# Kernel optimization log

Hardware: AMD Instinct MI355X
Metric: run time of the kernel (lower is better)

## Reference

```python
"""Hybrid bidirectional encoder trunk (DEPTH layers) applied to two request batches with shared weights.

Each layer: pre-RMSNorm -> ONE combined input projection whose columns are partitioned into
[q | k | v | ssm-input | attention-gate | ssm-gate]. Branch A is a bidirectional S5-style MIMO
complex-diagonal state-space layer (32 groups of 16 channels, 64-dim complex state per group,
ZOH discretisation, associative scan forward and backward, sum of the two directions, + D*u, then
GELU and a GLU that projects to D_MODEL). Branch B is bidirectional grouped-query attention (16 q /
4 kv heads, head_dim 64) with per-head RMS-normalised q/k and 2-D axial rotary positions over the
token grid (row = t // GRID_W, col = t % GRID_W), swept in 128-query blocks, then projected to
D_MODEL. Branches are merged by per-channel sigmoid gates computed from the normalised input, then
one output projection adds to the residual. Then pre-RMSNorm squared-ReLU MLP (4*D_MODEL).

Inputs:  x_prompt (BATCH, SEQ, D_MODEL), x_sample (DEC_BATCH, DEC_SEQ, D_MODEL), weights stacked
         with a leading DEPTH axis.
Outputs: (y_prompt (BATCH, SEQ, D_MODEL), y_sample (DEC_BATCH, DEC_SEQ, D_MODEL)).
"""
import math
import jax, jax.numpy as jnp
from jax import lax

D_MODEL = 1024
BATCH = 16
SEQ = 4096
DEPTH = 2
DEC_BATCH = 2
DEC_SEQ = 8192

GRID_W = 64
N_Q_HEADS = 16
N_KV_HEADS = 4
HEAD_DIM = 64
Q_BLOCK = 128
ROPE_THETA = 10000.0
AXIS_DIM = HEAD_DIM // 2
Q_WIDTH = N_Q_HEADS * HEAD_DIM
KV_WIDTH = N_KV_HEADS * HEAD_DIM
SSM_WIDTH = 512
SSM_GROUP = 16
N_SSM_GROUPS = SSM_WIDTH // SSM_GROUP
SSM_STATE = 64
N_DIRECTIONS = 2
STEP_MIN = 1e-3
STEP_MAX = 1e-1
D_FF = 4 * D_MODEL
EPS = 1e-6
IN_WIDTH = Q_WIDTH + 2 * KV_WIDTH + SSM_WIDTH + 2 * D_MODEL
SPLIT_POINTS = (
    Q_WIDTH,
    Q_WIDTH + KV_WIDTH,
    Q_WIDTH + 2 * KV_WIDTH,
    Q_WIDTH + 2 * KV_WIDTH + SSM_WIDTH,
    Q_WIDTH + 2 * KV_WIDTH + SSM_WIDTH + D_MODEL,
)


def rms_norm(x, gain):
    xf = x.astype(jnp.float32)
    xf = xf * lax.rsqrt(jnp.mean(xf * xf, axis=-1, keepdims=True) + EPS)
    return (xf * gain.astype(jnp.float32)).astype(x.dtype)


def axial_rope_tables(seq_len):
    """cos/sin of shape (L, HEAD_DIM//2): first AXIS_DIM//2 pairs use the row index,
    the remaining pairs use the column index."""
    rows = seq_len // GRID_W
    row_idx = jnp.broadcast_to(jnp.arange(rows)[:, None], (rows, GRID_W)).reshape(seq_len)
    col_idx = jnp.broadcast_to(jnp.arange(GRID_W)[None, :], (rows, GRID_W)).reshape(seq_len)
    inv_freq = ROPE_THETA ** (-jnp.arange(0, AXIS_DIM, 2, dtype=jnp.float32) / AXIS_DIM)
    ang_r = row_idx.astype(jnp.float32)[:, None] * inv_freq[None, :]
    ang_c = col_idx.astype(jnp.float32)[:, None] * inv_freq[None, :]
    ang = jnp.concatenate([ang_r, ang_c], axis=-1)
    return jnp.cos(ang), jnp.sin(ang)


def apply_axial_rope(x, cos, sin):
    xf = x.astype(jnp.float32).reshape(*x.shape[:-1], HEAD_DIM // 2, 2)
    x1, x2 = xf[..., 0], xf[..., 1]
    c = cos[:, None, :]
    s = sin[:, None, :]
    out = jnp.stack([x1 * c - x2 * s, x1 * s + x2 * c], axis=-1).reshape(x.shape)
    return out.astype(x.dtype)


def gqa_attention(q, k, v):
    """Bidirectional GQA swept over 128-query blocks.
    q (B, L, Hq, Dh), k/v (B, L, Hkv, Dh) -> (B, L, Hq*Dh)."""
    b, l = q.shape[0], q.shape[1]
    rep = N_Q_HEADS // N_KV_HEADS
    n_blocks = l // Q_BLOCK
    qb = q.reshape(b, n_blocks, Q_BLOCK, N_KV_HEADS, rep, HEAD_DIM).transpose(1, 0, 2, 3, 4, 5)
    scale = HEAD_DIM ** -0.5

    def block(q_blk):
        s = jnp.einsum("bqgrd,bkgd->bgrqk", q_blk, k,
                       preferred_element_type=jnp.float32) * scale
        p = jax.nn.softmax(s, axis=-1)
        return jnp.einsum("bgrqk,bkgd->bqgrd", p.astype(v.dtype), v)

    o = lax.map(block, qb)
    return o.transpose(1, 0, 2, 3, 4, 5).reshape(b, l, Q_WIDTH)


def _linear_recurrence(e1, e2):
    a1, x1 = e1
    a2, x2 = e2
    return a1 * a2, a2 * x1 + x2


def s5_bidirectional(u, lam_re, lam_im, log_step, b_re, b_im, c_re, c_im, d_skip):
    """u (B, L, SSM_WIDTH); direction-stacked params: lam (2, G, P), log_step (2, G),
    b (2, G, P, 16), c (2, G, 16, P); d_skip (SSM_WIDTH,). Returns (B, L, SSM_WIDTH)."""
    bsz, l, _ = u.shape
    uf = u.astype(jnp.float32).reshape(bsz, l, N_SSM_GROUPS, SSM_GROUP)
    lam = lax.complex(lam_re.astype(jnp.float32), lam_im.astype(jnp.float32))
    step = jnp.exp(log_step.astype(jnp.float32))
    lam_bar = jnp.exp(lam * step[..., None])
    b = lax.complex(b_re.astype(jnp.float32), b_im.astype(jnp.float32))
    b_bar = ((lam_bar - 1.0) / lam)[..., None] * b
    c = lax.complex(c_re.astype(jnp.float32), c_im.astype(jnp.float32))

    def one_sequence(useq):
        ucx = useq.astype(jnp.complex64)
        outs = []
        for direction, rev in ((0, False), (1, True)):
            bu = jnp.einsum("gpc,lgc->lgp", b_bar[direction], ucx)
            a = jnp.broadcast_to(lam_bar[direction], bu.shape)
            _, h = lax.associative_scan(_linear_recurrence, (a, bu), reverse=rev, axis=0)
            outs.append(jnp.einsum("gcp,lgp->lgc", c[direction], h).real)
        return outs[0] + outs[1]

    y = lax.map(one_sequence, uf)
    y = y + d_skip.astype(jnp.float32).reshape(N_SSM_GROUPS, SSM_GROUP) * uf
    return y.reshape(bsz, l, SSM_WIDTH).astype(u.dtype)


def encoder_layer(x, cos, sin, norm_mix, w_in, q_norm, k_norm, w_attn_proj,
                  lam_re, lam_im, log_step, b_re, b_im, c_re, c_im, d_skip,
                  w_glu_a, w_glu_b, w_out, norm_mlp, w_ff1, w_ff2):
    bsz, l, _ = x.shape
    xn = rms_norm(x, norm_mix)
    proj = xn @ w_in
    q, k, v, u, g_attn, g_ssm = jnp.split(proj, SPLIT_POINTS, axis=-1)

    q = rms_norm(q.reshape(bsz, l, N_Q_HEADS, HEAD_DIM), q_norm)
    k = rms_norm(k.reshape(bsz, l, N_KV_HEADS, HEAD_DIM), k_norm)
    q = apply_axial_rope(q, cos, sin)
    k = apply_axial_rope(k, cos, sin)
    v = v.reshape(bsz, l, N_KV_HEADS, HEAD_DIM)
    attn_out = gqa_attention(q, k, v) @ w_attn_proj

    y = jax.nn.gelu(s5_bidirectional(u, lam_re, lam_im, log_step, b_re, b_im, c_re, c_im, d_skip))
    ssm_out = (y @ w_glu_a) * jax.nn.sigmoid(y @ w_glu_b)

    merged = jax.nn.sigmoid(g_attn) * attn_out + jax.nn.sigmoid(g_ssm) * ssm_out
    x = x + merged @ w_out

    h = rms_norm(x, norm_mlp)
    x = x + jnp.square(jax.nn.relu(h @ w_ff1)) @ w_ff2
    return x


def setup_inputs(seed: int = 0) -> dict:
    key = jax.random.key(seed)
    ks = jax.random.split(key, 24)
    f32 = jnp.float32

    def normal(k, shape, scale):
        return jax.random.normal(k, shape, f32) * scale

    n_idx = jnp.arange(SSM_STATE, dtype=f32)
    lam_shape = (DEPTH, N_DIRECTIONS, N_SSM_GROUPS, SSM_STATE)
    return {
        "x_prompt": jax.random.normal(ks[0], (BATCH, SEQ, D_MODEL), f32),
        "x_sample": jax.random.normal(ks[1], (DEC_BATCH, DEC_SEQ, D_MODEL), f32),
        "norm_mix": 1.0 + normal(ks[2], (DEPTH, D_MODEL), 0.02),
        "w_in": normal(ks[3], (DEPTH, D_MODEL, IN_WIDTH), D_MODEL ** -0.5),
        "q_norm": 1.0 + normal(ks[4], (DEPTH, HEAD_DIM), 0.02),
        "k_norm": 1.0 + normal(ks[5], (DEPTH, HEAD_DIM), 0.02),
        "w_attn_proj": normal(ks[6], (DEPTH, Q_WIDTH, D_MODEL), Q_WIDTH ** -0.5),
        "ssm_lambda_re": -0.5 + normal(ks[7], lam_shape, 0.01),
        "ssm_lambda_im": math.pi * n_idx + normal(ks[8], lam_shape, 0.01),
        "ssm_log_step": jax.random.uniform(ks[9], (DEPTH, N_DIRECTIONS, N_SSM_GROUPS), f32,
                                           math.log(STEP_MIN), math.log(STEP_MAX)),
        "ssm_b_re": normal(ks[10], (DEPTH, N_DIRECTIONS, N_SSM_GROUPS, SSM_STATE, SSM_GROUP), SSM_GROUP ** -0.5),
        "ssm_b_im": normal(ks[11], (DEPTH, N_DIRECTIONS, N_SSM_GROUPS, SSM_STATE, SSM_GROUP), SSM_GROUP ** -0.5),
        "ssm_c_re": normal(ks[12], (DEPTH, N_DIRECTIONS, N_SSM_GROUPS, SSM_GROUP, SSM_STATE), SSM_STATE ** -0.5),
        "ssm_c_im": normal(ks[13], (DEPTH, N_DIRECTIONS, N_SSM_GROUPS, SSM_GROUP, SSM_STATE), SSM_STATE ** -0.5),
        "ssm_d": normal(ks[14], (DEPTH, SSM_WIDTH), 1.0),
        "w_glu_a": normal(ks[15], (DEPTH, SSM_WIDTH, D_MODEL), SSM_WIDTH ** -0.5),
        "w_glu_b": normal(ks[16], (DEPTH, SSM_WIDTH, D_MODEL), SSM_WIDTH ** -0.5),
        "w_out": normal(ks[17], (DEPTH, D_MODEL, D_MODEL), D_MODEL ** -0.5),
        "norm_mlp": 1.0 + normal(ks[18], (DEPTH, D_MODEL), 0.02),
        "w_ff1": normal(ks[19], (DEPTH, D_MODEL, D_FF), D_MODEL ** -0.5),
        "w_ff2": normal(ks[20], (DEPTH, D_FF, D_MODEL), D_FF ** -0.5),
    }


def reference(x_prompt, x_sample, norm_mix, w_in, q_norm, k_norm, w_attn_proj,
              ssm_lambda_re, ssm_lambda_im, ssm_log_step, ssm_b_re, ssm_b_im,
              ssm_c_re, ssm_c_im, ssm_d, w_glu_a, w_glu_b, w_out, norm_mlp, w_ff1, w_ff2):
    def trunk(x):
        cos, sin = axial_rope_tables(x.shape[1])
        for i in range(DEPTH):
            x = encoder_layer(
                x, cos, sin, norm_mix[i], w_in[i], q_norm[i], k_norm[i], w_attn_proj[i],
                ssm_lambda_re[i], ssm_lambda_im[i], ssm_log_step[i], ssm_b_re[i], ssm_b_im[i],
                ssm_c_re[i], ssm_c_im[i], ssm_d[i], w_glu_a[i], w_glu_b[i], w_out[i],
                norm_mlp[i], w_ff1[i], w_ff2[i])
        return x

    y_prompt = trunk(x_prompt)
    y_sample = trunk(x_sample)
    return (y_prompt, y_sample)
```

## Files before the change

kernel.hip:

```cpp
#include <hip/hip_runtime.h>
#include <hip/hip_cooperative_groups.h>
#include <cstdio>
namespace cg = cooperative_groups;

typedef unsigned short u16;
typedef __attribute__((ext_vector_type(8))) short bf16x8;
typedef __attribute__((ext_vector_type(4))) float f32x4;
typedef __attribute__((ext_vector_type(16))) float f32x16;
typedef __attribute__((ext_vector_type(4))) unsigned u32x4;
typedef __attribute__((ext_vector_type(2))) unsigned u32x2;
typedef __attribute__((ext_vector_type(2))) float f32x2;
typedef __attribute__((ext_vector_type(2))) __bf16 bf16v2;

#define DI __device__ __forceinline__
#ifndef PROBE_MASK
#define PROBE_MASK 0
#endif
#ifndef STAGGER_SLEEP
#define STAGGER_SLEEP 0
#endif
#ifndef N_LAUNCH_MODE
#define N_LAUNCH_MODE 1
#endif

// ... 391 lines not shown
DI const float* xrow(const P& p, int layer, int tok) {
  if (layer == 0) return tok < NTP ? p.in[0] + (size_t)tok * 1024 : p.in[1] + (size_t)(tok - NTP) * 1024;
  return p.out + (size_t)tok * 1024;
}
DI void phase_convert(const P& p, const float* __restrict__ src0, const float* __restrict__ src1) {
  const int TID = opaque_tid();
  const int lane = TID & 63, wave = TID >> 6;
  u16* XN = (u16*)(p.ws + WS_XN);
  float* SSQ = (float*)(p.ws + WS_SSQ);
  for (int tok = blockIdx.x * 8 + wave; tok < NT; tok += gridDim.x * 8) {
    const float* x = tok < NTP ? src0 + (size_t)tok * 1024 : src1 + (size_t)(tok - NTP) * 1024;
    float4 v[4];
    float ss = 0.f;
#pragma unroll
    for (int i = 0; i < 4; ++i) {
      v[i] = *(const float4*)(x + i * 256 + lane * 4);
      ss += v[i].x * v[i].x + v[i].y * v[i].y + v[i].z * v[i].z + v[i].w * v[i].w;
    }
#pragma unroll
    for (int o = 32; o >= 1; o >>= 1) ss += __shfl_xor(ss, o);
    if (lane < 4) SSQ[(size_t)lane * NT + tok] = lane == 0 ? ss : 0.f;
#pragma unroll
    for (int i = 0; i < 4; ++i) {
      u32x2 o;
      o[0] = pk2(v[i].x, v[i].y);
      o[1] = pk2(v[i].z, v[i].w);
      *(u32x2*)(XN + (size_t)tok * 1024 + i * 256 + lane * 4) = o;
    }
  }
}

DI void phase_scan(const P& p, int layer) {
  const int TID = opaque_tid();
  const int gtid = blockIdx.x * 512 + TID, nth = gridDim.x * 512;
  const float2* LP = (const float2*)(p.ws + WS_LPOW);
  for (int i = gtid; i < 18 * 4096; i += nth) {
    int pp = i & 63, dir = (i >> 6) & 1, g = (i >> 7) & 31, seq = i >> 12;
    int c0 = seq < 16 ? seq * 128 : 2048 + (seq - 16) * 256;
    int nc = seq < 16 ? 128 : 256;
    float2 a = LP[(size_t)(((layer * 2 + dir) * 32 + g) * 64 + pp) * 33 + 32];
    const float2* S = (const float2*)(p.ws + WS_S) + ((size_t)(g * NCH + c0) * 256 + dir * 128 + pp * 2) / 2;
    unsigned* H = (unsigned*)((u16*)(p.ws + WS_ASSM) + (size_t)(g * NCH + c0) * ASTR + 512 + dir * 128 + pp * 2);
    float hr = 0.f, hi = 0.f;
    for (int cb = 0; cb < nc; cb += 16) {
      float2 sv[16];
#pragma unroll
      for (int k = 0; k < 16; ++k) {
        const int c = dir == 0 ? cb + k : nc - 1 - cb - k;
        sv[k] = S[(size_t)c * 128];
      }
#pragma unroll
      for (int k = 0; k < 16; ++k) {
        const int c = dir == 0 ? cb + k : nc - 1 - cb - k;
        H[(size_t)c * (ASTR / 2)] = pk2(hr, hi);
        const float nr = a.x * hr - a.y * hi + sv[k].x;
        hi = a.x * hi + a.y * hr + sv[k].y;
        hr = nr;
      }
    }
  }
}

#define MFMA32(a, b, c) __builtin_amdgcn_mfma_f32_32x32x16_bf16((a), (b), (c), 0, 0, 0)
DI void attn_item(const P& pin, int layer, int seq_start, int L, int head, int qb) {
  const int TID = opaque_tid();
  struct { unsigned char* ws; } p;
  p.ws = pin.ws;
  asm volatile("" : "+s"(p.ws));
  extern __shared__ __attribute__((aligned(16))) unsigned char smem[];
  const u16* Q = (const u16*)(p.ws + WS_Q);
  const u16* KB = (const u16*)(p.ws + WS_K);
  const u16* VT = (const u16*)(p.ws + WS_VT);
  const int tid = TID, wave = tid >> 6, lane = tid & 63, r = lane & 31, h = lane >> 5;
  const int kvh = head >> 2;
  const int q0 = seq_start + qb * 512 + wave * 64;
  bf16x8 qf[2][4];
#pragma unroll
  for (int nt = 0; nt < 2; ++nt)
#pragma unroll
    for (int ds = 0; ds < 4; ++ds)
      qf[nt][ds] = gld<bf16x8>(Q + (size_t)(q0 + nt * 32 + r) * 1024 + head * 64 + ds * 16 + h * 8);
#pragma unroll
  for (int nt = 0; nt < 2; ++nt)
#pragma unroll
    for (int ds = 0; ds < 4; ++ds) asm volatile("" ::"v"(qf[nt][ds]));
  bool no_check;
  {
    float gq = fabsf(pin.in[4][layer * 64 + lane]), gk = fabsf(pin.in[5][layer * 64 + lane]);
#pragma unroll
    for (int o = 32; o >= 1; o >>= 1) { gq = fmaxf(gq, __shfl_xor(gq, o)); gk = fmaxf(gk, __shfl_xor(gk, o)); }
    no_check = __builtin_amdgcn_readfirstlane(11.5416f * 1.01f * gq * gk <= 15.5f ? 1 : 0) != 0;
  }
  const int srow = tid >> 3, spos = tid & 7, scc = spos ^ ((srow >> 1) & 7);
  const u16* kg = KB + ((size_t)kvh * NT + seq_start + srow) * 64 + scc * 8;
  const u16* vg = VT + (size_t)(kvh * 64 + srow) * NT + seq_start + scc * 8;
  unsigned char* ldst = smem + tid * 16;
  const int nkt = L >> 6;
  const int pr = ((r >> 4) * 16) + (((r >> 2) & 1) * 8) + (((r >> 3) & 1) * 4) + (r & 3);
  int koff[4];
#pragma unroll
  for (int ds = 0; ds < 4; ++ds) koff[ds] = pr * 128 + (((ds * 2 + h) ^ ((pr >> 1) & 7)) << 4);
  const int vxh = ((r >> 1) & 7) >> 1;
  const int vbase = 8192 + r * 128 + ((h ^ ((r >> 1) & 1)) << 4);

  f32x16 o[2][2];
#pragma unroll
  for (int a = 0; a < 2; ++a)
#pragma unroll
    for (int b = 0; b < 2; ++b)
#pragma unroll
      for (int j = 0; j < 16; ++j) o[a][b][j] = 0.f;
  float mrun[2] = {0.f, 0.f}, lrun[2] = {0.f, 0.f};


#define ATT_STAGE(T, B) do { GLDS(kg + (size_t)(T) * 128 * 64, ldst + (B) * 32768); GLDS(vg + (T) * 128, ldst + (B) * 32768 + 8192); \
    GLDS(kg + (size_t)(T) * 128 * 64 + 64 * 64, ldst + (B) * 32768 + 16384); GLDS(vg + (T) * 128 + 64, ldst + (B) * 32768 + 16384 + 8192); } while (0)
  const int nst = nkt >> 1;
  ATT_STAGE(0, 0);
  ATT_STAGE(1, 1);
  int bcur = 0;
  for (int st = 0; st < nst; ++st) {
    if (st + 1 < nst) { WAIT_V(4); } else { WAIT_V(0); }
    BAR;
    if (st + 2 < nst) {
      int bn = bcur + 2; if (bn >= 3) bn -= 3;
      ATT_STAGE(st + 2, bn);
    }
    const unsigned char* sbase = smem + bcur * 32768;
    auto qk = [&](const int hx, f32x16 (&sc)[2]) {
      const unsigned char* kb = sbase + (hx >> 1) * 16384 + (hx & 1) * 4096;
      bf16x8 kf[4];
#pragma unroll
      for (int ds = 0; ds < 4; ++ds) kf[ds] = *(const bf16x8*)(kb + koff[ds]);
      if (no_check) {
        f32x16 z16;
#pragma unroll
        for (int j = 0; j < 16; ++j) z16[j] = 0.f;
#pragma unroll
        for (int nt = 0; nt < 2; ++nt) sc[nt] = MFMA32(kf[0], qf[nt][0], z16);
      } else {
#pragma unroll
        for (int nt = 0; nt < 2; ++nt) {
#pragma unroll
          for (int j = 0; j < 16; ++j) sc[nt][j] = -mrun[nt];
          sc[nt] = MFMA32(kf[0], qf[nt][0], sc[nt]);
        }
      }
#pragma unroll
      for (int ds = 1; ds < 4; ++ds)
#pragma unroll
        for (int nt = 0; nt < 2; ++nt) sc[nt] = MFMA32(kf[ds], qf[nt][ds], sc[nt]);
    };
    auto sm_pv = [&](const int hx, f32x16 (&sc)[2], f32x16 (&pend)[2], const bool has_pend) {
      const bool chk = !no_check;
      const unsigned char* kb = sbase + (hx >> 1) * 16384;
      const int kt = hx & 1;
      bf16x8 vf[2][2];
#pragma unroll
      for (int s2 = 0; s2 < 2; ++s2)
#pragma unroll
        for (int mt = 0; mt < 2; ++mt) vf[s2][mt] = *(const bf16x8*)(kb + vbase + (((kt * 2 + s2) ^ vxh) << 5) + mt * 4096);
      float mx[2] = {0.f, 0.f};
      if (chk) {
#pragma unroll
        for (int nt = 0; nt < 2; ++nt) {
          float m0 = sc[nt][0];
#pragma unroll
          for (int j = 1; j < 16; ++j) m0 = fmaxf(m0, sc[nt][j]);
          mx[nt] = m0;
        }
      }
      if (chk && __any((fabsf(mx[0]) > 16.0f) | (fabsf(mx[1]) > 16.0f))) {
#pragma unroll
        for (int nt = 0; nt < 2; ++nt) {
          const float mp = fmaxf(mx[nt], __shfl_xor(mx[nt], 32));
          const float dm = (fabsf(mp) > 12.0f) ? mp : 0.0f;
          const float alpha = __builtin_amdgcn_exp2f(-dm);
          mrun[nt] += dm;
          lrun[nt] *= alpha;
#pragma unroll
          for (int j = 0; j < 16; ++j) sc[nt][j] -= dm;
          if (has_pend) {
#pragma unroll
            for (int j = 0; j < 16; ++j) pend[nt][j] -= dm;
          }
#pragma unroll
          for (int mt = 0; mt < 2; ++mt)
#pragma unroll
            for (int j = 0; j < 16; ++j) o[mt][nt][j] *= alpha;
        }
      }
#pragma unroll
      for (int nt = 0; nt < 2; ++nt) {
        float sum = 0.f;
#pragma unroll
        for (int j = 0; j < 16; ++j) { float pv = __builtin_amdgcn_exp2f(sc[nt][j]); sc[nt][j] = pv; sum += pv; }
        lrun[nt] += sum;
      }
#pragma unroll
      for (int s2 = 0; s2 < 2; ++s2) {
        bf16x8 pf[2];
#pragma unroll
        for (int nt = 0; nt < 2; ++nt) {
          u32x4 pk;
#pragma unroll
          for (int i = 0; i < 4; ++i) pk[i] = pk2(sc[nt][s2 * 8 + 2 * i], sc[nt][s2 * 8 + 2 * i + 1]);
          pf[nt] = __builtin_bit_cast(bf16x8, pk);
        }
#pragma unroll
        for (int mt = 0; mt < 2; ++mt)
#pragma unroll
          for (int nt = 0; nt < 2; ++nt) o[mt][nt] = MFMA32(vf[s2][mt], pf[nt], o[mt][nt]);
      }
    };
    f32x16 sa[2], sb[2];
    qk(0, sa);
    qk(1, sb); sm_pv(0, sa, sb, true);
    qk(2, sa); sm_pv(1, sb, sa, true);
    qk(3, sb); sm_pv(2, sa, sb, true);
    sm_pv(3, sb, sa, false);
    bcur = bcur + 1; if (bcur >= 3) bcur = 0;
  }
  unsigned char* ws2 = pin.ws;
  asm volatile("" : "+s"(ws2));
  u16* O = (u16*)(ws2 + WS_ATTO);
  const int tid2 = opaque_tid();
  const int r2 = tid2 & 31, h2 = (tid2 >> 5) & 1;
  const int q0b = seq_start + qb * 512 + (tid2 >> 6) * 64;
#pragma unroll
  for (int nt = 0; nt < 2; ++nt) {
    float l = lrun[nt] + __shfl_xor(lrun[nt], 32);
    float inv = 1.0f / l;
    const int tok = q0b + nt * 32 + r2;
#pragma unroll
    for (int mt = 0; mt < 2; ++mt)
#pragma unroll
      for (int jg = 0; jg < 4; ++jg) {
        u32x2 ov;
        ov[0] = pk2(o[mt][nt][jg * 4 + 0] * inv, o[mt][nt][jg * 4 + 1] * inv);
        ov[1] = pk2(o[mt][nt][jg * 4 + 2] * inv, o[mt][nt][jg * 4 + 3] * inv);
        gst<u32x2>(O + (size_t)tok * 1024 + head * 64 + mt * 32 + jg * 8 + h2 * 4, ov);
      }
  }
  WAIT_L(0);
  BAR;
}


enum { EK_Q = 0, EK_K, EK_V, EK_U, EK_S, EK_Y, EK_M0, EK_M1, EK_M2, EK_M3, EK_M4, EK_OUT, EK_FF1, EK_FF2 };
struct Job {
  const u16* A; const u16* Bt;
  int lda, ldb, gsB, tmB, K, kind, tm, tn, layer;
};

DI void stage_acc(AccT& acc, unsigned char* smem, const int tid, const int linear = 0) {
  const int wid = tid >> 6, lane = tid & 63, wr = wid >> 2, wc = wid & 3, fr = lane & 15, fq = lane >> 4;
#if PROBE_MASK
  if (linear) {
    int k = 0;
#pragma unroll
    for (int ai = 0; ai < 2; ++ai)
#pragma unroll
      for (int bj = 0; bj < 2; ++bj)
#pragma unroll
        for (int m = 0; m < 4; ++m)
#pragma unroll
          for (int n = 0; n < 2; ++n) {
            u32x2 w;
            w[0] = pk2(acc[ai][bj][m][n][0], acc[ai][bj][m][n][1]);
            w[1] = pk2(acc[ai][bj][m][n][2], acc[ai][bj][m][n][3]);
            *(u32x2*)(smem + tid * 8 + k * 4096) = w;
            ++k;
          }
    return;
  }
#endif
#pragma unroll
  for (int ai = 0; ai < 2; ++ai)
#pragma unroll
    for (int bj = 0; bj < 2; ++bj)
#pragma unroll
      for (int m = 0; m < 4; ++m)
#pragma unroll
        for (int n = 0; n < 2; ++n) {
          const int col = bj * 128 + wc * 32 + n * 16 + fr;
          const int row0 = ai * 128 + wr * 64 + m * 16 + fq * 4;
          u32x2 w;
          w[0] = pk2(acc[ai][bj][m][n][0], acc[ai][bj][m][n][1]);
          w[1] = pk2(acc[ai][bj][m][n][2], acc[ai][bj][m][n][3]);
          *(u32x2*)(smem + col * 512 + (((row0 >> 3) ^ (col & 31)) << 4) + ((row0 & 4) << 1)) = w;
        }
}
DI void unpack8(const u32x4 u, float* f) {
#pragma unroll
  for (int i = 0; i < 4; ++i) { f[2 * i] = __uint_as_float(u[i] << 16); f[2 * i + 1] = __uint_as_float(u[i] & 0xffff0000u); }
}
DI u32x4 pack8(const float* f) {
  u32x4 o;
#pragma unroll
  for (int i = 0; i < 4; ++i) o[i] = pk2(f[2 * i], f[2 * i + 1]);
  return o;
}

DI float tok_rstd(const unsigned char* ws, int tok) {
  const float* q = (const float*)(ws + WS_SSQ) + tok;
  return rsqrtf((q[0] + q[NT] + q[2 * NT] + q[3 * (size_t)NT]) * (1.0f / 1024.0f) + 1e-6f);
}
DI void run_epilogue(const P& pin, const Job& jb, AccT& acc) {
  extern __shared__ __attribute__((aligned(16))) unsigned char smem[];
  const int TID = opaque_tid();
  P p = pin;
  asm volatile("" : "+s"(p.ws), "+s"(p.out));
  const int tm = jb.tm, tn = jb.tn, layer = jb.layer & 255, kind = jb.kind;
  const int nit = (jb.layer & 256) ? 8 : (jb.layer & 512) ? 1 : (jb.layer & 1024) ? 0 : 16;
#if PROBE_MASK
  if (kind == -1) return;
  if (kind == -3) {
    u32x4 z; z[0] = acc[0][0][0][0][0] > 1e30f ? 1u : 0u; z[1] = 2; z[2] = 3; z[3] = 4;
    for (int it = 0; it < 16; ++it) {
      const int q = it * 512 + TID;
      *(u32x4*)((u16*)(p.ws + WS_FF) + (size_t)(tn * 256 + (q >> 5)) * 4096 + tm * 256 + (q & 31) * 8) = z;
    }
    return;
  }
#endif
  if (kind == EK_S) {
    float* Sg = (float*)(p.ws + WS_S) + (size_t)tn * 256 * 256;
    epi_for(acc, [&](const int row0, const int col, const f32x4 v) { *(f32x4*)(Sg + (size_t)col * 256 + row0) = v; });
    return;
  }
#if PROBE_MASK
  if (jb.layer & 16384) { if (acc[1][1][3][1][3] == 12345.678f) smem[TID] = 1; }
  if (!(jb.layer & 2048))
  for (int rep = (jb.layer & 8192) ? 4 : 1; rep > 0; --rep)
#endif
  stage_acc(acc, smem, TID, (jb.layer & 4096) ? 1 : 0);
  float* lrs = (float*)(smem + 131072);
  if ((kind <= EK_U || kind == EK_M2 || kind == EK_M3 || kind == EK_FF1) && TID < 256) lrs[TID] = tok_rstd(p.ws, tn * 256 + TID);
  __syncthreads();
  const bool two_pass = kind == EK_Q || kind == EK_K || kind == EK_Y || kind == EK_M1 || kind == EK_M2 || kind == EK_M4;
  if (two_pass) {
    auto slot_of = [&](const int it, int& col, int& c) -> unsigned char* {
      const int q = it * 512 + TID;
      col = q >> 5; c = q & 31;
      return smem + col * 512 + ((c ^ (col & 31)) << 4);
    };
    if (kind == EK_M1 || kind == EK_M2 || kind == EK_M4) {
      const u16* T1 = (const u16*)(p.ws + WS_Q) + (size_t)(tn * 256) * 1024 + tm * 256;
      const u16* T2 = (const u16*)(p.ws + WS_ASSM) + (size_t)(tn * 256) * 1024 + tm * 256;
      if (kind == EK_M1) {
#pragma unroll 8
        for (int it = 0; it < 16; ++it) {
          int col, c; unsigned char* sl = slot_of(it, col, c);
          float f[8], a[8], r[8];
          unpack8(gld<u32x4>(T1 + (size_t)col * 1024 + c * 8), a);
          unpack8(*(const u32x4*)sl, f);
#pragma unroll
          for (int i = 0; i < 8; ++i) r[i] = f[i] * a[i];
          *(u32x4*)sl = pack8(r);
        }
      } else if (kind == EK_M2) {
#pragma unroll 8
        for (int it = 0; it < 16; ++it) {
          int col, c; unsigned char* sl = slot_of(it, col, c);
          float f[8], a[8], r[8];
          unpack8(gld<u32x4>(T1 + (size_t)col * 1024 + c * 8), a);
          unpack8(*(const u32x4*)sl, f);
          const float tr = lrs[col];
#pragma unroll
          for (int i = 0; i < 8; ++i) r[i] = sigmoidf_(f[i] * tr) * a[i];
          *(u32x4*)sl = pack8(r);
        }
      } else {
#pragma unroll 8
        for (int it = 0; it < 16; ++it) {
          int col, c; unsigned char* sl = slot_of(it, col, c);
          float f[8], a[8], b[8], r[8];
          unpack8(gld<u32x4>(T1 + (size_t)col * 1024 + c * 8), a);
          unpack8(gld<u32x4>(T2 + (size_t)col * 1024 + c * 8), b);
          unpack8(*(const u32x4*)sl, f);
#pragma unroll
          for (int i = 0; i < 8; ++i) r[i] = b[i] * f[i] + a[i];
          *(u32x4*)sl = pack8(r);
        }
      }
    } else if (kind == EK_Y) {
      const int g = tn / 10, ch0 = (tn % 10) * 256;
      const float* dsk = p.in[14] + layer * 512 + g * 16 + (TID & 1) * 8;
      const f32x4 d0 = *(const f32x4*)dsk, d1 = *(const f32x4*)(dsk + 4);
      const u16* UU = (const u16*)(p.ws + WS_ASSM) + ((size_t)g * NCH + ch0) * ASTR + tm * 256;
#pragma unroll 8
      for (int it = 0; it < 16; ++it) {
        int col, c; unsigned char* sl = slot_of(it, col, c);
        float f[8], u[8], r[8];
        unpack8(gld<u32x4>(UU + (size_t)col * ASTR + c * 8), u);
        unpack8(*(const u32x4*)sl, f);
#pragma unroll
        for (int i = 0; i < 4; ++i) { r[i] = gelu_tanh(f[i] + d0[i] * u[i]); r[4 + i] = gelu_tanh(f[4 + i] + d1[i] * u[4 + i]); }
        *(u32x4*)sl = pack8(r);
      }
    } else {
      const float* gn = (kind == EK_Q ? p.in[4] : p.in[5]) + layer * 64 + (TID & 7) * 8;
      const f32x4 g0 = *(const f32x4*)gn, g1 = *(const f32x4*)(gn + 4);
      const float qs = (kind == EK_Q) ? 0.125f * 1.4426950408889634f : 1.0f;
      const int i0 = (TID & 7) * 4;
#pragma unroll 4
      for (int it = 0; it < 16; ++it) {
        int col, c; unsigned char* sl = slot_of(it, col, c);
        const int tok = tn * 256 + col;
        const int pos = tok < NTP ? (tok & 4095) : ((tok - NTP) & 8191);
        const float* rp = (const float*)(p.ws + WS_ROPE) + 2 * ((i0 < 16) ? (pos >> 6) * 16 + i0 : (pos & 63) * 16 + i0 - 16);
        const f32x4 cs0 = gld<f32x4>(rp), cs1 = gld<f32x4>(rp + 4);
        float f[8], r[8];
        unpack8(*(const u32x4*)sl, f);
        const float tr = lrs[col];
        float ss = 0.f;
#pragma unroll
        for (int i = 0; i < 8; ++i) { f[i] *= tr; ss += f[i] * f[i]; }
        ss += __shfl_xor(ss, 1); ss += __shfl_xor(ss, 2); ss += __shfl_xor(ss, 4);
        const float rstd = rsqrtf(ss * (1.0f / 64.0f) + 1e-6f) * qs;
        const float x0 = f[0] * rstd * g0[0], x1 = f[1] * rstd * g0[1], x2 = f[2] * rstd * g0[2], x3 = f[3] * rstd * g0[3];
        const float x4 = f[4] * rstd * g1[0], x5 = f[5] * rstd * g1[1], x6 = f[6] * rstd * g1[2], x7 = f[7] * rstd * g1[3];
        r[0] = x0 * cs0[0] - x1 * cs0[1]; r[1] = x0 * cs0[1] + x1 * cs0[0];
        r[2] = x2 * cs0[2] - x3 * cs0[3]; r[3] = x2 * cs0[3] + x3 * cs0[2];
        r[4] = x4 * cs1[0] - x5 * cs1[1]; r[5] = x4 * cs1[1] + x5 * cs1[0];
        r[6] = x6 * cs1[2] - x7 * cs1[3]; r[7] = x6 * cs1[3] + x7 * cs1[2];
        *(u32x4*)sl = pack8(r);
      }
    }
#pragma unroll 4
    for (int it = 0; it < 16; ++it) {
      int col, c; unsigned char* sl = slot_of(it, col, c);
      const u32x4 v = *(const u32x4*)sl;
      u16* dst;
      if (kind == EK_Q) dst = (u16*)(p.ws + WS_Q) + (size_t)(tn * 256 + col) * 1024 + (tm * 4 + (c >> 3)) * 64 + (c & 7) * 8;
      else if (kind == EK_K) dst = (u16*)(p.ws + WS_K) + ((size_t)(c >> 3) * NT + tn * 256 + col) * 64 + (c & 7) * 8;
      else if (kind == EK_Y) dst = (u16*)(p.ws + WS_Y) + (size_t)(tn / 10) * NT * 16 + (size_t)((tn % 10) * 256 + col) * 512 + tm * 256 + c * 8;
      else dst = (u16*)(p.ws + WS_Q) + (size_t)(tn * 256 + col) * 1024 + tm * 256 + c * 8;
      gst<u32x4>(dst, v);
    }
    __syncthreads();
    return;
  }
  if (kind == EK_OUT || kind == EK_FF2) {
    const int cc = tm * 256 + (TID & 31) * 8;
#pragma unroll 1
    for (int it0 = 0; it0 < 16; it0 += 4) {
      f32x4 X0[4], X1[4];
#pragma unroll
      for (int k = 0; k < 4; ++k) {
        const int tok = tn * 256 + (((it0 + k) * 512 + TID) >> 5);
        const float* x = (kind == EK_OUT) ? xrow(p, layer, tok) + cc : p.out + (size_t)tok * 1024 + cc;
        X0[k] = gld<f32x4>(x); X1[k] = gld<f32x4>(x + 4);
      }
#pragma unroll
      for (int k = 0; k < 4; ++k) {
        const int q = (it0 + k) * 512 + TID;
        const int col = q >> 5, c = q & 31;
        const int tok = tn * 256 + col;
        float f[8], r[8];
        unpack8(*(const u32x4*)(smem + col * 512 + ((c ^ (col & 31)) << 4)), f);
        float* o = p.out + (size_t)tok * 1024 + cc;
        f32x4 o0, o1;
        float ss = 0.f;
#pragma unroll
        for (int i = 0; i < 4; ++i) { o0[i] = X0[k][i] + f[i]; o1[i] = X1[k][i] + f[4 + i]; r[i] = o0[i]; r[4 + i] = o1[i]; ss += o0[i] * o0[i] + o1[i] * o1[i]; }
        gst<f32x4>(o, o0); gst<f32x4>(o + 4, o1);
        gst<u32x4>((u16*)(p.ws + WS_XN) + (size_t)tok * 1024 + cc, pack8(r));
        ss += __shfl_xor(ss, 1); ss += __shfl_xor(ss, 2); ss += __shfl_xor(ss, 4); ss += __shfl_xor(ss, 8); ss += __shfl_xor(ss, 16);
        if (c == 0) ((float*)(p.ws + WS_SSQ))[(size_t)tm * NT + tok] = ss;
      }
    }
    __syncthreads();
    return;
  }
#pragma unroll 2
  for (int it = 0; it < nit; ++it) {
    const int q = it * 512 + TID;
    int col = q >> 5, c = q & 31;
    if (kind == EK_U) { col = (q >> 1) & 255; c = ((q >> 9) << 1) | (q & 1); }
    const u32x4 sv = *(const u32x4*)(smem + col * 512 + ((c ^ (col & 31)) << 4));
    float f[8], r[8];
    unpack8(sv, f);
#if PROBE_MASK
    if (kind == -2) { if (f[0] > 1e30f) *(u32x4*)(p.ws + WS_FF) = sv; continue; }
#endif
    switch (kind) {
      case EK_V: {
        {
          const int tok0 = tn * 256 + c * 8;
#pragma unroll
          for (int i = 0; i < 8; ++i) r[i] = f[i] * lrs[c * 8 + i];
          gst<u32x4>((u16*)(p.ws + WS_VT) + (size_t)col * NT + tok0, pack8(r));
        }
      } break;
      case EK_U: {
        const int tok = tn * 256 + col, g = (tm - 6) * 16 + (c >> 1);
        const float tr = lrs[col];
#pragma unroll
        for (int i = 0; i < 8; ++i) r[i] = f[i] * tr;
        gst<u32x4>((u16*)(p.ws + WS_ASSM) + ((size_t)g * NCH + (tok >> 5)) * ASTR + (tok & 31) * 16 + (c & 1) * 8, pack8(r));
      } break;
      case EK_M0: case EK_M3: {
        const size_t o = (size_t)(tn * 256 + col) * 1024 + tm * 256 + c * 8;
        const float tr = (kind == EK_M3) ? lrs[col] : 1.0f;
#pragma unroll
        for (int i = 0; i < 8; ++i) r[i] = sigmoidf_(f[i] * tr);
        gst<u32x4>((kind == EK_M3 ? (u16*)(p.ws + WS_ASSM) : (u16*)(p.ws + WS_Q)) + o, pack8(r));
      } break;
      case EK_FF1: {
        const float tr = lrs[col];
#pragma unroll
        for (int i = 0; i < 8; ++i) { const float a = fmaxf(f[i] * tr, 0.f); r[i] = a * a; }
        gst<u32x4>((u16*)(p.ws + WS_FF) + ((size_t)(tn * 16 + tm) << 16) + col * 256 + c * 8, pack8(r));
      } break;
    }
  }
  __syncthreads();
}

DI void make_job(const P& pin, int layer, int s, int w, int step, Job& jb) {
  struct { unsigned char* ws; } p;
  p.ws = pin.ws;
  asm volatile("" : "+s"(p.ws));
  const u16* XN = (const u16*)(p.ws + WS_XN);
  jb.layer = layer; jb.gsB = 16; jb.tmB = 0;
  if (s == 1) {
    int g = w / 10;
    jb.A = (const u16*)(p.ws + WS_W1T) + ((size_t)layer * 32 + g) * 256 * 512;
    jb.Bt = (const u16*)(p.ws + WS_ASSM) + (size_t)w * 256 * ASTR;
    jb.lda = 512; jb.ldb = ASTR; jb.K = 512; jb.kind = EK_S; jb.tm = 0; jb.tn = w;
    return;
  }
  if (s == 3) {
    int gc = w >> 1, rt = w & 1, g = gc / 10;
    jb.A = (const u16*)(p.ws + WS_WYT) + (((size_t)layer * 32 + g) * 512 + rt * 256) * ASTR;
    jb.Bt = (const u16*)(p.ws + WS_ASSM) + (size_t)gc * 256 * ASTR;
    jb.lda = ASTR; jb.ldb = ASTR; jb.K = ASTR; jb.kind = EK_Y; jb.tm = rt; jb.tn = gc;
    return;
  }
  const int nft = (s == 0) ? 8 : (s == 6) ? 16 : 4;
  int tt, ft; tile_map(w, nft, tt, ft);
  jb.tm = ft; jb.tn = tt;
  jb.lda = 1024; jb.ldb = 1024; jb.K = 1024;
  if (s == 0) {
    const u16* W = (const u16*)(p.ws + WS_WT_IN) + (size_t)layer * 4096 * 1024 + (size_t)ft * 256 * 1024;
    const u16* X = XN + (size_t)tt * 256 * 1024;
    if (ft == 5) { jb.A = X; jb.Bt = W; jb.kind = EK_V; }
    else { jb.A = W; jb.Bt = X; jb.kind = ft < 4 ? EK_Q : ft == 4 ? EK_K : EK_U; }
  } else if (s == 4) {
    jb.kind = EK_M0 + step;
    if (step < 2) {
      jb.A = (const u16*)(p.ws + (step == 0 ? WS_WT_GB : WS_WT_GA)) + (size_t)layer * 1024 * 512 + (size_t)ft * 256 * 512;
      jb.Bt = (const u16*)(p.ws + WS_Y) + (size_t)tt * 256 * 16;
      jb.lda = 512; jb.ldb = 16; jb.gsB = NT * 16; jb.K = 512;
    } else if (step < 4) {
      jb.A = (const u16*)(p.ws + WS_WT_IN) + (size_t)layer * 4096 * 1024 + (size_t)((step == 2 ? 3072 : 2048) + ft * 256) * 1024;
      jb.Bt = XN + (size_t)tt * 256 * 1024;
    } else {
      jb.A = (const u16*)(p.ws + WS_WT_AP) + (size_t)layer * 1024 * 1024 + (size_t)ft * 256 * 1024;
      jb.Bt = (const u16*)(p.ws + WS_ATTO) + (size_t)tt * 256 * 1024;
    }
  } else if (s == 5) {
    jb.A = (const u16*)(p.ws + WS_WT_OUT) + (size_t)layer * 1024 * 1024 + (size_t)ft * 256 * 1024;
    jb.Bt = (const u16*)(p.ws + WS_Q) + (size_t)tt * 256 * 1024; jb.kind = EK_OUT;
  } else if (s == 6) {
    jb.A = (const u16*)(p.ws + WS_WT_FF1) + (size_t)layer * 4096 * 1024 + (size_t)ft * 256 * 1024;
    jb.Bt = XN + (size_t)tt * 256 * 1024; jb.kind = EK_FF1;
  } else {
    jb.A = (const u16*)(p.ws + WS_WT_FF2) + (size_t)layer * 1024 * 4096 + (size_t)ft * 256 * 4096;
    jb.Bt = (const u16*)(p.ws + WS_FF) + ((size_t)tt * 16 << 16);
    jb.lda = 4096; jb.ldb = 256; jb.tmB = 1; jb.K = 4096; jb.kind = EK_FF2;
  }
}

DI void phase_jobs(const P& p, int layer, int s, int probe = 0) {
  int nitems, nsteps = 1, nattn = 0;
  switch (s) {
    case 0: nitems = 2560; break;
    case 1: nitems = 320; break;
    case 3: nitems = 3200; nattn = 2560; break;
    case 4: nitems = 1280; nsteps = 5; break;
    case 5: nitems = 1280; break;
    case 6: nitems = 5120; break;
    default: nitems = 1280; break;
  }
#if STAGGER_SLEEP
  if (s != 3) {
    const int slot = (blockIdx.x >> 3) & 31;
    for (int i = 0; i < slot; ++i) __builtin_amdgcn_s_sleep(STAGGER_SLEEP);
  }
#endif
  for (int w = blockIdx.x; w < nitems; w += gridDim.x) {
    if (w < nattn) {
      int seq_start, L, head, qb;
      if (w < 512) {
        int xcd = w & 7, r = w >> 3;
        int seq = xcd >> 2, kvh = xcd & 3;
        seq_start = NTP + seq * 8192; L = 8192; head = kvh * 4 + (r >> 4); qb = r & 15;
      } else {
        int w2 = w - 512, xcd = w2 & 7, r = w2 >> 3;
        int grp = (r >> 5) * 8 + xcd, within = r & 31;
        int seq = grp >> 2, kvh = grp & 3;
        seq_start = seq * 4096; L = 4096; head = kvh * 4 + (within >> 3); qb = within & 7;
      }
      attn_item(p, layer, seq_start, L, head, qb);
    } else {
      for (int step = 0; step < nsteps; ++step) {
        Job jb;
        make_job(p, layer, s, w - nattn, step, jb);
#if PROBE_MASK
        if (probe == 2 || probe == 3) jb.kind = -1;
        if (probe == 3) jb.K = jb.K / 2;
#endif
        gemm_tile(jb.A, jb.Bt, jb.lda, jb.ldb, jb.gsB, jb.tmB, jb.K, [&](AccT& acc) {
          int w2 = w - nattn, st2 = step;
          asm volatile("" : "+s"(w2), "+s"(st2));
          Job j2;
          make_job(p, layer, s, w2, st2, j2);
#if PROBE_MASK
          if (probe == 2 || probe == 3) j2.kind = -1;
          if (probe == 4) j2.kind = -2;
          if (probe == 6) j2.layer |= 256;
          if (probe == 7) j2.layer |= 512;
          if (probe == 8) j2.layer |= 1024 | 2048;
          if (probe == 9) j2.layer |= 1024;
          if (probe == 10) j2.layer |= 1024 | 4096;
          if (probe == 11) j2.layer |= 1024 | 8192;
          if (probe == 12) j2.layer |= 1024 | 2048 | 16384;
          if (probe == 5) j2.kind = -3;
#endif
          run_epilogue(p, j2, acc);
        });
      }
    }
  }
}

DI void run_phase(const P& pin, int ph, int probe = 0) {
  P p = pin;
  asm volatile("" : "+s"(p.ws), "+s"(p.out));
  int layer = (ph - 3) / 8, s = (ph - 3) % 8;
  if (s == 2) phase_scan(p, layer);
  else phase_jobs(p, layer, s, probe);
}

__global__ void __launch_bounds__(512, 2) mega_coop(P p) {
  cg::grid_group grid = cg::this_grid();
  phase_prep_a(p);
  grid.sync();
  phase_prep_b(p);
  grid.sync();
  phase_prep_c(p);
  phase_convert(p, p.in[0], p.in[1]);
  grid.sync();
  for (int ph = 3; ph < NPHASE; ++ph) {
    run_phase(p, ph);
#if PROBE_MASK
    {
      const int s_ = (ph - 3) % 8;
      bool rep = false;
      if ((PROBE_MASK & 1) && s_ == 3) rep = true;
      if ((PROBE_MASK & 2) && (s_ == 0 || s_ == 4 || s_ == 6)) rep = true;
      if ((PROBE_MASK & 4) && (s_ == 1 || s_ == 2)) rep = true;
      if ((PROBE_MASK & 8) && s_ == 6) run_phase(p, ph, (PROBE_MASK >> 4));
      if (rep) run_phase(p, ph);
    }
#endif
    if (ph + 1 < NPHASE) grid.sync();
  }
}
#if N_LAUNCH_MODE == 0
__global__ void __launch_bounds__(512, 2) mega_one(P p) {
  run_phase(p, p.ph_lo);
}
#endif

extern "C" void kernel_launch(void* const* d_in, const int* in_sizes, int n_in, void* d_out, int out_size, void* d_ws, size_t ws_size,
                              hipStream_t stream) {
  static int grid = 0;
  if (grid == 0) {
    if (n_in != 21 || ws_size < WS_END) { fprintf(stderr, "kernel_launch: unexpected n_in %d / ws_size %zu (need %zu)\n", n_in, ws_size, (size_t)WS_END); grid = -1; return; }
    int dev = 0, cus = 0, per_cu = 0;
    hipGetDevice(&dev);
    hipDeviceGetAttribute(&cus, hipDeviceAttributeMultiprocessorCount, dev);
    hipFuncSetAttribute((const void*)mega_coop, hipFuncAttributeMaxDynamicSharedMemorySize, LDS_BYTES);
#if N_LAUNCH_MODE == 0
    hipFuncSetAttribute((const void*)mega_one, hipFuncAttributeMaxDynamicSharedMemorySize, LDS_BYTES);
#endif
    hipOccupancyMaxActiveBlocksPerMultiprocessor(&per_cu, (const void*)mega_coop, 512, LDS_BYTES);
    if (per_cu < 1) { fprintf(stderr, "kernel_launch: occupancy query says %d blocks/CU\n", per_cu); per_cu = 1; }
    (void)hipGetLastError();
    grid = cus * 1;
  }
  if (grid < 0) return;
  P p{};
  for (int i = 0; i < 21; ++i) p.in[i] = (const float*)d_in[i];
  p.out = (float*)d_out;
  p.ws = (unsigned char*)d_ws;
#if N_LAUNCH_MODE == 1
  p.ph_lo = 0; p.ph_hi = NPHASE;
  void* args[] = {&p};
  hipError_t e = hipLaunchCooperativeKernel((const void*)mega_coop, dim3(grid), dim3(512), args, LDS_BYTES, stream);
  if (e != hipSuccess) fprintf(stderr, "cooperative launch failed: %s (grid %d)\n", hipGetErrorString(e), grid);
#else
  for (int ph = 0; ph < NPHASE; ++ph) {
    p.ph_lo = ph; p.ph_hi = ph + 1;
    hipLaunchKernelGGL(mega_one, dim3(grid), dim3(512), LDS_BYTES, stream, p);
  }
#endif
}
```

Before: 10.30 ms.

## Fuse SSM chunk scan into S-GEMM epilogue and remap MLP tile order

The S-phase GEMM epilogue no longer writes the fp32 S tiles to global memory. It stages them in shared memory and runs the per-chunk complex recurrence in place, writing packed bf16 states straight into the ASSM buffer. The separate scan phase and its grid-wide sync are skipped in the cooperative path. The FF1 phase also gets an XCD-aware tile mapping meant to improve L2 locality. The risk is a serial 128/256-step loop inside the epilogue, where only a subset of threads are active, and a possible dependence on work the old scan phase did that may not all be reproduced.

Result: no change. 10.26 ms (-0.4%).

```diff
diff --git a/kernel.hip b/kernel.hip
--- a/kernel.hip
+++ b/kernel.hip
@@ -717,6 +717,8 @@
   return o;
 }
 
+DI float bflo(unsigned u) { return __uint_as_float(u << 16); }
+DI float bfhi(unsigned u) { return __uint_as_float(u & 0xffff0000u); }
 DI float tok_rstd(const unsigned char* ws, int tok) {
   const float* q = (const float*)(ws + WS_SSQ) + tok;
   return rsqrtf((q[0] + q[NT] + q[2 * NT] + q[3 * (size_t)NT]) * (1.0f / 1024.0f) + 1e-6f);
@@ -740,8 +742,28 @@
   }
 #endif
   if (kind == EK_S) {
-    float* Sg = (float*)(p.ws + WS_S) + (size_t)tn * 256 * 256;
-    epi_for(acc, [&](const int row0, const int col, const f32x4 v) { *(f32x4*)(Sg + (size_t)col * 256 + row0) = v; });
+    stage_acc(acc, smem, TID);
+    __syncthreads();
+    const int g = tn / 10, ct = tn % 10;
+    const int pp = TID & 63, dir = (TID >> 6) & 1, sq = TID >> 7;
+    const int nseq = ct < 8 ? 2 : 1, nc = ct < 8 ? 128 : 256;
+    if (sq < nseq) {
+      const float2 a = ((const float2*)(p.ws + WS_LPOW))[(size_t)(((layer * 2 + dir) * 32 + g) * 64 + pp) * 33 + 32];
+      const int n = dir * 128 + pp * 2;
+      unsigned* H = (unsigned*)((u16*)(p.ws + WS_ASSM) + ((size_t)g * NCH + ct * 256 + sq * nc) * ASTR + 512 + n);
+      float hr = 0.f, hi = 0.f;
+#pragma unroll 8
+      for (int k = 0; k < nc; ++k) {
+        const int c = dir == 0 ? k : nc - 1 - k;
+        const int col = sq * nc + c;
+        gst<unsigned>(H + (size_t)c * (ASTR / 2), pk2(hr, hi));
+        const unsigned sv = *(const unsigned*)(smem + col * 512 + (((n >> 3) ^ (col & 31)) << 4) + (n & 7) * 2);
+        const float nr = a.x * hr - a.y * hi + bflo(sv);
+        hi = a.x * hi + a.y * hr + bfhi(sv);
+        hr = nr;
+      }
+    }
+    __syncthreads();
     return;
   }
 #if PROBE_MASK
@@ -956,6 +978,11 @@
   }
   const int nft = (s == 0) ? 8 : (s == 6) ? 16 : 4;
   int tt, ft; tile_map(w, nft, tt, ft);
+  if (s == 6) {
+    const int xcd = w & 7, r = w >> 3, blk = r >> 5, i = r & 31;
+    ft = (blk & 1) * 8 + (i & 7);
+    tt = ((blk >> 1) * 4 + (i >> 3)) * 8 + xcd;
+  }
   jb.tm = ft; jb.tn = tt;
   jb.lda = 1024; jb.ldb = 1024; jb.K = 1024;
   if (s == 0) {
@@ -1070,6 +1097,7 @@
   phase_convert(p, p.in[0], p.in[1]);
   grid.sync();
   for (int ph = 3; ph < NPHASE; ++ph) {
+    if ((ph - 3) % 8 == 2) continue;
     run_phase(p, ph);
 #if PROBE_MASK
     {
```
